# Performance work log

Hardware: AMD Instinct MI355X
Metric: run time of the kernel (lower is better)

Reference implementation:

```python
"""Hybrid chunk-causal encoder layer: parallel gated token mixers + SwiGLU FFN + per-layer input embeddings.

Inputs:
  x          (BATCH, SEQ, D_MODEL) float32   residual stream
  p          (DEPTH, BATCH, SEQ, PLE_DIM) float32  per-layer input embeddings
  positions  (BATCH, SEQ) int32              absolute frame positions (rotary)
  + per-layer weights stacked on a leading DEPTH axis.
Output:
  (BATCH, SEQ, D_MODEL) float32

Per layer:
  h  = RMSNorm_pre(x)
  z  = h @ W_in  -> [pool channels | q latent | kv latent | shared rope key]
  ya = PoolMixer(pool channels) @ W_up_pool     (multi-scale trailing means minus token)
  yb = MLA(q latent, kv latent, rope key) @ W_up_mla  (block-causal chunk mask)
  g  = sigmoid(h @ W_gate)  (one per-channel gate per branch)
  x += RMSNorm_post((g_a * ya + g_b * yb) @ W_out)
  x += RMSNorm_post(SwiGLU(RMSNorm_pre(x)))
  x += RMSNorm_post((p[i] @ W_ple_proj) * sigmoid(RMSNorm_pre(x) @ W_ple_gate))
"""
import jax, jax.numpy as jnp
from jax import lax

D_MODEL = 4096
BATCH = 1
SEQ = 8192
DEPTH = 1

CHUNK = 64
Q_BLOCK = 128
PLE_DIM = 256
EPS = 1e-6

POOL_WINDOWS = (2, 4, 8, 16)
POOL_GROUPS = len(POOL_WINDOWS)
POOL_WIDTH = D_MODEL // 2
POOL_GROUP_WIDTH = POOL_WIDTH // POOL_GROUPS

N_HEADS = 16
QK_NOPE_DIM = 128
QK_ROPE_DIM = 64
QK_DIM = QK_NOPE_DIM + QK_ROPE_DIM
V_HEAD_DIM = 128
MLA_WIDTH = N_HEADS * V_HEAD_DIM
Q_LORA_RANK = D_MODEL // 4
KV_LORA_RANK = 512
ROPE_THETA = 10000.0

IN_WIDTH = POOL_WIDTH + Q_LORA_RANK + KV_LORA_RANK + QK_ROPE_DIM
N_BRANCHES = 2

D_FF = -(-8 * D_MODEL // (3 * 256)) * 256


def rms_norm(x, g):
    xf = x.astype(jnp.float32)
    xf = xf * lax.rsqrt(jnp.mean(xf * xf, axis=-1, keepdims=True) + EPS)
    return (xf * g.astype(jnp.float32)).astype(x.dtype)


def rope_tables(positions):
    inv_freq = ROPE_THETA ** (-jnp.arange(0, QK_ROPE_DIM, 2, dtype=jnp.float32) / QK_ROPE_DIM)
    ang = positions.astype(jnp.float32)[..., None] * inv_freq
    return jnp.cos(ang), jnp.sin(ang)


def apply_rope(x, cos, sin):
    xf = x.astype(jnp.float32)
    x1, x2 = xf[..., :QK_ROPE_DIM // 2], xf[..., QK_ROPE_DIM // 2:]
    out = jnp.concatenate([x1 * cos - x2 * sin, x1 * sin + x2 * cos], axis=-1)
    return out.astype(x.dtype)


def pool_mixer(u, w_pool, pool_scale):
    b, s, _ = u.shape
    uf = u.astype(jnp.float32).reshape(b, s, POOL_GROUPS, POOL_GROUP_WIDTH)
    cs = jnp.pad(jnp.cumsum(uf, axis=1), ((0, 0), (1, 0), (0, 0), (0, 0)))
    t = jnp.arange(s)
    outs = []
    for g, w in enumerate(POOL_WINDOWS):
        start = jnp.maximum(t + 1 - w, 0)
        cnt = (t + 1 - start).astype(jnp.float32)[None, :, None]
        win_sum = cs[:, 1:, g] - cs[:, start, g]
        outs.append(win_sum / cnt - uf[:, :, g])
    pooled = jnp.stack(outs, axis=2).astype(u.dtype)
    mixed = jnp.einsum('bsgc,gcd->bsgd', pooled, w_pool)
    return mixed.reshape(b, s, POOL_WIDTH) * pool_scale


def mla_mixer(q_lat, kv_lat, k_rope, cos, sin, q_norm, kv_norm, w_q_b, w_kv_b):
    b, s, _ = q_lat.shape
    q = jnp.einsum('bsr,rhd->bshd', rms_norm(q_lat, q_norm), w_q_b)
    q_nope = q[..., :QK_NOPE_DIM]
    q_rope = apply_rope(q[..., QK_NOPE_DIM:], cos[:, :, None], sin[:, :, None])
    kv = jnp.einsum('bsr,rhd->bshd', rms_norm(kv_lat, kv_norm), w_kv_b)
    k_nope, v = kv[..., :QK_NOPE_DIM], kv[..., QK_NOPE_DIM:]
    k_rope = apply_rope(k_rope, cos, sin)
    scale = QK_DIM ** -0.5
    n_blocks = s // Q_BLOCK

    def to_blocks(a):
        return a.reshape(b, n_blocks, Q_BLOCK, *a.shape[2:]).swapaxes(0, 1)

    key_chunk = jnp.arange(s) // CHUNK
    q_starts = jnp.arange(n_blocks) * Q_BLOCK

    def attend(args):
        qn, qr, start = args
        sc = (jnp.einsum('bqhd,bkhd->bhqk', qn, k_nope, preferred_element_type=jnp.float32)
              + jnp.einsum('bqhd,bkd->bhqk', qr, k_rope, preferred_element_type=jnp.float32)) * scale
        q_chunk = (start + jnp.arange(Q_BLOCK)) // CHUNK
        mask = key_chunk[None, :] <= q_chunk[:, None]
        sc = jnp.where(mask[None, None], sc, -jnp.inf)
        pr = jax.nn.softmax(sc, axis=-1).astype(v.dtype)
        return jnp.einsum('bhqk,bkhd->bqhd', pr, v)

    out = lax.map(attend, (to_blocks(q_nope), to_blocks(q_rope), q_starts))
    return out.swapaxes(0, 1).reshape(b, s, MLA_WIDTH)


def setup_inputs(seed: int = 0) -> dict:
    key = jax.random.key(seed)
    ks = jax.random.split(key, 32)
    f32 = jnp.float32

    def dense(k, shape, fan_in):
        return jax.random.normal(k, shape, f32) * (fan_in ** -0.5)

    def gain(k, dim):
        return 1.0 + 0.1 * jax.random.normal(k, (DEPTH, dim), f32)

    offset = jax.random.randint(ks[2], (BATCH, 1), 0, 1024, dtype=jnp.int32)
    positions = offset + jnp.arange(SEQ, dtype=jnp.int32)[None, :]
    return {
        "x": jax.random.normal(ks[0], (BATCH, SEQ, D_MODEL), f32),
        "p": jax.random.normal(ks[1], (DEPTH, BATCH, SEQ, PLE_DIM), f32),
        "positions": positions,
        "norm_mix_pre": gain(ks[3], D_MODEL),
        "norm_mix_post": gain(ks[4], D_MODEL),
        "w_in": dense(ks[5], (DEPTH, D_MODEL, IN_WIDTH), D_MODEL),
        "q_norm": gain(ks[6], Q_LORA_RANK),
        "kv_norm": gain(ks[7], KV_LORA_RANK),
        "w_q_b": dense(ks[8], (DEPTH, Q_LORA_RANK, N_HEADS, QK_DIM), Q_LORA_RANK),
        "w_kv_b": dense(ks[9], (DEPTH, KV_LORA_RANK, N_HEADS, QK_NOPE_DIM + V_HEAD_DIM), KV_LORA_RANK),
        "w_pool": dense(ks[10], (DEPTH, POOL_GROUPS, POOL_GROUP_WIDTH, POOL_GROUP_WIDTH), POOL_GROUP_WIDTH),
        "pool_scale": gain(ks[11], POOL_WIDTH),
        "w_up_pool": dense(ks[12], (DEPTH, POOL_WIDTH, D_MODEL), POOL_WIDTH),
        "w_up_mla": dense(ks[13], (DEPTH, MLA_WIDTH, D_MODEL), MLA_WIDTH),
        "w_branch_gate": dense(ks[14], (DEPTH, D_MODEL, N_BRANCHES, D_MODEL), D_MODEL),
        "w_out": dense(ks[15], (DEPTH, D_MODEL, D_MODEL), D_MODEL),
        "norm_ffn_pre": gain(ks[16], D_MODEL),
        "norm_ffn_post": gain(ks[17], D_MODEL),
        "w_ffn_gate": dense(ks[18], (DEPTH, D_MODEL, D_FF), D_MODEL),
        "w_ffn_up": dense(ks[19], (DEPTH, D_MODEL, D_FF), D_MODEL),
        "w_ffn_down": dense(ks[20], (DEPTH, D_FF, D_MODEL), D_FF),
        "norm_ple_pre": gain(ks[21], D_MODEL),
        "w_ple_gate": dense(ks[22], (DEPTH, D_MODEL, D_MODEL), D_MODEL),
        "w_ple_proj": dense(ks[23], (DEPTH, PLE_DIM, D_MODEL), PLE_DIM),
        "norm_ple_post": gain(ks[24], D_MODEL),
    }


def reference(x, p, positions, norm_mix_pre, norm_mix_post, w_in, q_norm, kv_norm, w_q_b, w_kv_b,
              w_pool, pool_scale, w_up_pool, w_up_mla, w_branch_gate, w_out, norm_ffn_pre,
              norm_ffn_post, w_ffn_gate, w_ffn_up, w_ffn_down, norm_ple_pre, w_ple_gate,
              w_ple_proj, norm_ple_post):
    cos, sin = rope_tables(positions)
    o1 = POOL_WIDTH
    o2 = o1 + Q_LORA_RANK
    o3 = o2 + KV_LORA_RANK
    for i in range(DEPTH):
        h = rms_norm(x, norm_mix_pre[i])
        z = jnp.einsum('bsd,de->bse', h, w_in[i])
        u_pool, q_lat, kv_lat, k_rope = z[..., :o1], z[..., o1:o2], z[..., o2:o3], z[..., o3:]
        ya = jnp.einsum('bsc,cd->bsd', pool_mixer(u_pool, w_pool[i], pool_scale[i]), w_up_pool[i])
        yb = jnp.einsum('bsc,cd->bsd',
                        mla_mixer(q_lat, kv_lat, k_rope, cos, sin, q_norm[i], kv_norm[i],
                                  w_q_b[i], w_kv_b[i]),
                        w_up_mla[i])
        gates = jax.nn.sigmoid(jnp.einsum('bsd,dge->bsge', h, w_branch_gate[i]))
        merged = gates[:, :, 0] * ya + gates[:, :, 1] * yb
        mix = jnp.einsum('bsd,de->bse', merged, w_out[i])
        x = x + rms_norm(mix, norm_mix_post[i])
        h2 = rms_norm(x, norm_ffn_pre[i])
        act = jax.nn.silu(jnp.einsum('bsd,df->bsf', h2, w_ffn_gate[i])) * jnp.einsum('bsd,df->bsf', h2, w_ffn_up[i])
        ffn = jnp.einsum('bsf,fd->bsd', act, w_ffn_down[i])
        x = x + rms_norm(ffn, norm_ffn_post[i])
        gate = jax.nn.sigmoid(jnp.einsum('bsd,de->bse', rms_norm(x, norm_ple_pre[i]), w_ple_gate[i]))
        pe = jnp.einsum('bsr,rd->bsd', p[i].astype(x.dtype), w_ple_proj[i])
        x = x + rms_norm(pe * gate, norm_ple_post[i])
    return x
```

## Files before the change

kernel.hip:

```cpp
#include <hip/hip_runtime.h>
#include <cstdio>
#include <cstdint>

namespace pg8 {
#define PG8_LAS __attribute__((address_space(3)))
typedef unsigned short bf16_t;
typedef short bf16x8 __attribute__((ext_vector_type(8)));
typedef float f32x4 __attribute__((ext_vector_type(4)));
typedef unsigned u32x4 __attribute__((ext_vector_type(4)));
typedef unsigned u32x2 __attribute__((ext_vector_type(2)));
constexpr int BM = 256, BK = 64, HALF = 128, HTB = HALF * BK * 2  , STAGE_BYTES = 8 * HTB, NXCD = 8, WGM = 8;

__host__ __device__ __forceinline__ int lds_byte(int r, int c) { const int st = (r >> 4) * 2 + (c >> 5), rr = r & 15, cc = c & 31, ob = rr * 64 + cc * 2; return st * 1024 + (ob ^ (((ob >> 9) & 1) << 5)); }
__host__ __device__ __forceinline__ void stage_rc(int b, int& R, int& C) { const int st = b / 1024, sb = b % 1024, swz = sb ^ (((sb >> 9) & 1) << 5); R = (st >> 1) * 16 + swz / 64; C = (st & 1) * 32 + (swz % 64) / 2; }
__host__ __device__ __forceinline__ int perm32(int rho) { const int n = rho >> 4, i = rho & 15; return 8 * (i >> 2) + 4 * n + (i & 3); }

struct Unit { int pm, pn; };
struct Gemm { const bf16_t* A; const bf16_t* Bt; int M, N, K, lda, ldb; };

struct StaticOrder {
    int nM, nN, nwg, G, c;
    __host__ __device__ void init(int M, int N, int G_, int c_) { nM = M / BM; nN = N / BM; nwg = nM * nN; G = G_; c = c_; }
    __host__ __device__ bool next(int i, Unit& u) const {
        const long L = (long)i * G + c; if (L >= nwg) return false;
// ... 354 lines not shown
}
__device__ __forceinline__ void attn_unit(ATT_LAS char* lds, const bf16* Q, const bf16* KV, const bf16* KRP, bf16* O, int h, int qb) {
    int tz = threadIdx.x; asm volatile("" : "+v"(tz));
    const int tid = tz, wid = __builtin_amdgcn_readfirstlane(tid >> 6), lane = tid & 63, r32 = lane & 31, hi = lane >> 5;
    const int ntw = 4 * qb + (wid >> 1) + 1, NT = 4 * qb + 4;
    bf16x8 qr[12];
    { const bf16* qrow = Q + (size_t)(qb * 256 + wid * 32 + r32) * 3072 + h * 192;
#pragma unroll
      for (int d0 = 0; d0 < 8; ++d0) qr[d0] = *(const bf16x8*)(qrow + d0 * 16 + hi * 8);
#pragma unroll
      for (int d0 = 0; d0 < 4; ++d0) qr[8 + d0] = *(const bf16x8*)(qrow + 128 + d0 * 16 + hi * 8); }
    ATT_LAS float* ws = (ATT_LAS float*)(lds + OFF_WS) + wid * 64; ATT_LAS float* li_l = ws; ATT_LAS float* al_l = ws + 32;
    float m_reg = -1e30f, l_reg = 0.f; f32x16 o[4] = {};
    unsigned offKN[2], offV[2], offKR;
#pragma unroll
    for (int i = 0; i < 2; ++i) { const int p = (wid * 2 + i) * 64 + lane; const int row = p >> 4, j = (p & 15) ^ (row & 15); offKN[i] = (unsigned)(row * 4096 + j * 8) * 2u;
        const int sub = p >> 5, q = p & 31, kk = (sub >> 2) * 8 + (q >> 2), col = (sub & 3) * 32 + (q & 3) * 8, key = (kk & ~0xC) | ((kk & 4) << 1) | ((kk & 8) >> 1);
        offV[i] = (unsigned)(key * 4096 + 128 + col) * 2u; }
    { const int p = wid * 64 + lane, row = p >> 3, j = (p & 7) ^ ((row >> 1) & 7); offKR = (unsigned)(row * 64 + j * 8) * 2u; }
    const int vb0 = (int)(uintptr_t)(lds + OFF_V) + v_rd_base(lane);
    const char* kvh = (const char*)(KV + h * 256);
#define ATT_GLDS(g, l) __builtin_amdgcn_global_load_lds((const unsigned*)(g), (ATT_LAS unsigned*)(l), 16, 0, 0)
#define ATT_DMA(bf, t) do { const char* kb_ = kvh + (size_t)(t) * (64 * 4096 * 2); const char* rb_ = (const char*)KRP + (size_t)(t) * (64 * 64 * 2);             \
        ATT_GLDS(kb_ + offKN[0], lds + OFF_KN + (bf) * SHM_KN + (wid * 2 + 0) * 1024); ATT_GLDS(kb_ + offKN[1], lds + OFF_KN + (bf) * SHM_KN + (wid * 2 + 1) * 1024); \
        ATT_GLDS(kb_ + offV[0], lds + OFF_V + (bf) * SHM_V + (wid * 2 + 0) * 1024); ATT_GLDS(kb_ + offV[1], lds + OFF_V + (bf) * SHM_V + (wid * 2 + 1) * 1024);       \
        ATT_GLDS(rb_ + offKR, lds + OFF_KR + (bf) * SHM_KR + wid * 1024); } while (0)
#define ATT_RESC(a) do { if (__any((a) < 1.f)) { if (hi == 0) al_l[r32] = (a); asm volatile("s_waitcnt lgkmcnt(0)" ::: "memory");              \
        _Pragma("unroll") for (int d_ = 0; d_ < 4; ++d_) _Pragma("unroll") for (int r = 0; r < 16; ++r) o[d_][r] *= al_l[crow(r, hi)]; } } while (0)
#define ATT_STEP(B, t) do { if ((t) + 1 < NT) ATT_DMA((B) ^ 1, (t) + 1);                                          \
        if ((t) < ntw) { f32x16 p0, p1; float mn, alpha; bf16x8 pa0, pa1, pa2, pa3;                               \
            qkt<B>(p0, p1, lds, r32, hi, qr); partialSM(p0, p1, m_reg, mn, alpha); ATT_RESC(alpha);              \
            finishSM(p0, p1, alpha, l_reg, pa0, pa1, pa2, pa3); SBAR(); pv_tile<B>(o, vb0, pa0, pa1, pa2, pa3); } \
        asm volatile("s_waitcnt vmcnt(0)" ::: "memory"); __syncthreads(); } while (0)
    ATT_DMA(0, 0); asm volatile("s_waitcnt vmcnt(0)" ::: "memory"); __syncthreads();
    for (int t = 0; t < NT; t += 2) { ATT_STEP(0, t); ATT_STEP(1, t + 1); }
    if (hi == 0) li_l[r32] = l_reg; asm volatile("s_waitcnt lgkmcnt(0)" ::: "memory");
    bf16* Ow = O + (size_t)(qb * 256 + wid * 32) * 2048 + h * 128;
#pragma unroll
    for (int r = 0; r < 16; ++r) { const int orow = crow(r, hi); const float rl = __builtin_amdgcn_rcpf(li_l[orow]);
#pragma unroll
        for (int d0 = 0; d0 < 4; ++d0) { const float v = o[d0][r] * rl; const float vn = __shfl_xor(v, 1);
            if ((r32 & 1) == 0) *(unsigned*)(Ow + (size_t)orow * 2048 + d0 * 32 + r32) = cvtpk(v, vn); } }
    __syncthreads();
#undef ATT_GLDS
#undef ATT_DMA
#undef ATT_RESC
#undef ATT_STEP
}
#undef SBAR
}

constexpr int NWAVES = 8;
constexpr int S_ = 8192, D_ = 4096, NZ = 3840, INW = 3648, NGATE = 8192, N1 = NZ + NGATE, PW = 2048, QLAT = 1024, KVLAT = 512, KROPE = 64;
constexpr int O1 = 2048, O2 = 3072, O3 = 3584;
constexpr int NHEAD = 16, NQ = 3072, NKV = 4096, MLAW = 2048, FF = 11008, NF1 = 2 * FF, PLE = 256;
constexpr float EPS = 1e-6f;
constexpr size_t MiB = 1u << 20;
constexpr size_t WS_CTL = 0, CTL_ZERO_BYTES = 1 * MiB;
constexpr size_t WS_W1 = 2 * MiB, WS_WPOOL = 96 * MiB, WS_WQ = 98 * MiB, WS_WKV = 104 * MiB, WS_WUPA = 108 * MiB, WS_WUPB = 124 * MiB, WS_WOUT = 140 * MiB,
                 WS_WF1 = 172 * MiB, WS_WF2 = 344 * MiB, WS_WPG = 430 * MiB, WS_WPP = 462 * MiB;
constexpr size_t WS_RA = 464 * MiB;
constexpr size_t WS_Z = 592 * MiB;
constexpr size_t WS_POOLED = 652 * MiB;
constexpr size_t WS_TMP = 592 * MiB;
constexpr size_t WS_RC = 720 * MiB;
constexpr size_t WS_Q = 784 * MiB, WS_KV = 832 * MiB, WS_MIXED = 896 * MiB, WS_MLAO = 928 * MiB;
constexpr size_t WS_ACT = 784 * MiB;
constexpr size_t WS_PBF = 960 * MiB, WS_COS = 964 * MiB, WS_SIN = 965 * MiB, WS_KROPE = 966 * MiB, WS_RSTD = 967 * MiB, WS_END = 968 * MiB;
static_assert(WS_ACT + (size_t)S_ * FF * 2 <= WS_PBF && WS_W1 + (size_t)N1 * D_ * 2 <= WS_WPOOL && WS_WF1 + (size_t)NF1 * D_ * 2 <= WS_WF2 && WS_WF2 + (size_t)D_ * FF * 2 <= WS_WPG, "d_ws map");
constexpr int CW_BAR = 4096;
constexpr int RING_BYTES = 131072, LDSCTL_OFF = RING_BYTES, MISC_OFF = LDSCTL_OFF + 320, LDS_BYTES = 147456;
static_assert(att::ATT_LDS_BYTES <= RING_BYTES, "attention LDS");

#define GAS __attribute__((address_space(1)))
#define LAS __attribute__((address_space(3)))
typedef unsigned short bf16;
typedef unsigned v4u __attribute__((ext_vector_type(4)));
typedef unsigned v2u __attribute__((ext_vector_type(2)));
typedef float f32x4 __attribute__((ext_vector_type(4)));
typedef GAS unsigned gu32;
#define RLX_AGENT __ATOMIC_RELAXED, __HIP_MEMORY_SCOPE_AGENT
#define LDS_WAIT() asm volatile("s_waitcnt lgkmcnt(0)" ::: "memory")
__device__ __forceinline__ unsigned f2bf(float f) { unsigned u = __builtin_bit_cast(unsigned, f); return (u + 0x7fffu + ((u >> 16) & 1u)) >> 16; }
__device__ __forceinline__ unsigned pk2(float lo, float hi) { return f2bf(lo) | (f2bf(hi) << 16); }
__device__ __forceinline__ float bflo(unsigned w) { return __uint_as_float(w << 16); }
__device__ __forceinline__ float bfhi(unsigned w) { return __uint_as_float(w & 0xffff0000u); }

#define XB_TMO      128
#define XB_XCNT(j)  (256  + 64 * (j))
#define XB_XSUB(j)  (1280 + 64 * (j))
#define XB_XGEN(j)  (2304 + 64 * (j))
#define XB_TOP      3328
#define XB_TOPGEN   3392
#define XCD_BAR_WORDS 3456
#define XB_SPIN_CAP (1u << 18)
__device__ __forceinline__ unsigned xb_ld(unsigned* p)              { return __hip_atomic_load(p, __ATOMIC_RELAXED, __HIP_MEMORY_SCOPE_AGENT); }
__device__ __forceinline__ unsigned xb_add(unsigned* p, unsigned v) { return __hip_atomic_fetch_add(p, v, __ATOMIC_RELAXED, __HIP_MEMORY_SCOPE_AGENT); }
__device__ __forceinline__ unsigned xb_xcc_id() { return (unsigned)__builtin_amdgcn_s_getreg((3 << 11) | 20) & 0xFu; }
#define XB_SPIN(cond, bar) do { unsigned _sp = 0; while (cond) { __builtin_amdgcn_s_sleep(1); \
    if ((++_sp & 255u) == 0u) { if (xb_ld(&(bar)[XB_TMO])) break; if (_sp > XB_SPIN_CAP) { atomicAdd(&(bar)[XB_TMO], 1u); break; } } } } while (0)
struct XcdBarrier { unsigned* bar; unsigned x; volatile LAS unsigned* st; };
__device__ __forceinline__ XcdBarrier xcd_barrier_post(unsigned* bar, volatile LAS unsigned* st) {
    XcdBarrier b; b.bar = bar; b.x = xb_xcc_id(); b.st = st;
    if (threadIdx.x == 0) (void)xb_add(&bar[XB_XCNT(b.x)], 1u);
    return b;
}
__device__ __forceinline__ void xcd_barrier_complete(unsigned* bar, unsigned x, unsigned& nloc, unsigned& nx) {
    const unsigned G = gridDim.x * gridDim.y * gridDim.z;
    unsigned sum, cnt, mine, sp = 0u;
    for (;;) {
        sum = 0u; cnt = 0u; mine = 0u;
#pragma unroll
        for (unsigned j = 0; j < 16; ++j) { const unsigned c = xb_ld(&bar[XB_XCNT(j)]); sum += c; cnt += (c > 0u) ? 1u : 0u; mine = (j == x) ? c : mine; }
        if (sum == G) break;
        __builtin_amdgcn_s_sleep(1);
        if ((++sp & 255u) == 0u) { if (xb_ld(&bar[XB_TMO])) break; if (sp > XB_SPIN_CAP) { atomicAdd(&bar[XB_TMO], 1u); break; } }
    }
    nloc = mine > 0u ? mine : 1u; nx = cnt > 0u ? cnt : 1u;
}
__device__ __forceinline__ void xcd_barrier(const XcdBarrier& b) {
    asm volatile("s_waitcnt vmcnt(0)" ::: "memory");
    __syncthreads();
    if (threadIdx.x == 0) {
        unsigned* bar = b.bar;
        __builtin_amdgcn_s_waitcnt(0);
        unsigned nloc = b.st[0], nx = b.st[1];
        if (nloc == 0u) { xcd_barrier_complete(bar, b.x, nloc, nx); b.st[0] = nloc; b.st[1] = nx; }
        const unsigned old = xb_add(&bar[XB_XSUB(b.x)], 1u);
        const unsigned gen = old / nloc;
        if (old + 1u == (gen + 1u) * nloc) {
            __builtin_amdgcn_fence(__ATOMIC_RELEASE, "agent");
            asm volatile("s_waitcnt vmcnt(0)" ::: "memory");
            const unsigned og = xb_add(&bar[XB_TOP], 1u);
            const unsigned tg = og / nx;
            if (og + 1u == (tg + 1u) * nx) xb_add(&bar[XB_TOPGEN], 1u);
            else XB_SPIN(xb_ld(&bar[XB_TOPGEN]) == tg, bar);
            __builtin_amdgcn_fence(__ATOMIC_ACQUIRE, "agent");
            xb_add(&bar[XB_XGEN(b.x)], 1u);
            asm volatile("s_waitcnt vmcnt(0)" ::: "memory");
        } else {
            XB_SPIN(xb_ld(&bar[XB_XGEN(b.x)]) == gen, bar);
            __builtin_amdgcn_fence(__ATOMIC_ACQUIRE, "agent");
            asm volatile("s_waitcnt vmcnt(0)" ::: "memory");
        }
    }
    __syncthreads();
}

__device__ __forceinline__ float wave_sum(float v) {
#pragma unroll
    for (int o = 1; o < 64; o <<= 1) v += __shfl_xor(v, o);
    return v;
}
struct TDesc { const float* src; const float* kscale; bf16* drow; int ldw, k0, perm; };
__device__ __forceinline__ TDesc tp_resolve(const float* W, const float* W2, const float* kscale, bf16* WT, int K, int Nd, int ldw, int kind, int item, int lane) {
    const int nblk = Nd / 64, kb = item / nblk, nb = item - kb * nblk, k0 = 64 * kb, n0 = 64 * nb;
    const int r = lane >> 4, c4 = (lane & 15) * 4;
    TDesc d; const float* src;
    if (kind == 1) { const int n = n0 + c4, q = n >> 3, s = (n >> 2) & 1; src = (s ? W2 : W) + 4 * q; }
    else src = W + n0 + c4;
    d.src = src + (size_t)(k0 + 2 * r) * ldw; d.kscale = kscale; d.drow = WT + (size_t)(n0 + lane) * K + k0; d.ldw = ldw; d.k0 = k0; d.perm = (kind == 2 && (nb % 3) == 2) ? 1 : 0;
    return d;
}
__device__ __forceinline__ void tp_load(const TDesc& d, f32x4 (&v)[16]) {
#pragma unroll
    for (int i = 0; i < 16; ++i) v[i] = *(const GAS f32x4*)(d.src + (size_t)(8 * (i >> 1) + (i & 1)) * d.ldw);
}
__device__ __forceinline__ void tp_finish(const TDesc& d, f32x4 (&v)[16], LAS unsigned* scr, int lane) {
    const int r = lane >> 4, c4 = (lane & 15) * 4;
    if (d.kscale) {
#pragma unroll
        for (int i = 0; i < 16; ++i) v[i] = v[i] * d.kscale[d.k0 + 8 * (i >> 1) + 2 * r + (i & 1)];
    }
#pragma unroll
    for (int m = 0; m < 8; ++m) { const f32x4 a = v[2 * m], b = v[2 * m + 1]; v4u w; w.x = pg8::cvt_pk_bf16(a.x, b.x); w.y = pg8::cvt_pk_bf16(a.y, b.y); w.z = pg8::cvt_pk_bf16(a.z, b.z); w.w = pg8::cvt_pk_bf16(a.w, b.w);
        *(LAS v4u*)(scr + (4 * m + r) * 68 + c4) = w; }
    LDS_WAIT(); asm volatile("" ::: "memory");
    const int ncol = d.perm ? 32 * (lane & 1) + (lane >> 1) : lane;
#pragma unroll
    for (int kc = 0; kc < 8; ++kc) { const LAS unsigned* s = scr + (4 * kc) * 68 + ncol; v4u o; o.x = s[0]; o.y = s[68]; o.z = s[136]; o.w = s[204]; *(GAS v4u*)(d.drow + 8 * kc) = o; }
    LDS_WAIT(); asm volatile("" ::: "memory");
}

struct Args { const float* in[25]; const int* pos; float* out; unsigned char* ws; };
__device__ __forceinline__ unsigned long long karg_u64(int off) { auto kp = (const __attribute__((address_space(4))) unsigned char*)__builtin_amdgcn_kernarg_segment_ptr(); asm volatile("" : "+s"(kp));
    return *(const __attribute__((address_space(4))) unsigned long long*)(kp + off); }

#define ROWF_LD4(base, i, h) (*(const GAS f32x4*)((const GAS char*)(base) + ((i) >> 1) * 4096 + lo32 + ((i) & 1) * 2048 + (h) * 16))
#define ROWF_ST4(base, i, h) (*(GAS f32x4*)((GAS char*)(base) + ((i) >> 1) * 4096 + lo32 + ((i) & 1) * 2048 + (h) * 16))
#define ROWB_LD8(base, i) (*(const GAS v4u*)((const GAS char*)(base) + ((i) >> 2) * 4096 + lo16 + ((i) & 3) * 1024))
#define ROWB_ST8(base, i) (*(GAS v4u*)((GAS char*)(base) + ((i) >> 2) * 4096 + lo16 + ((i) & 3) * 1024))
#define GAIN_LD4(gl, i, h) (*(const LAS f32x4*)((const LAS char*)(gl) + (i) * 2048 + lo32 + (h) * 16))
__device__ __forceinline__ float sq4(f32x4 a) { return (a.x * a.x + a.y * a.y) + (a.z * a.z + a.w * a.w); }
template <bool HN>
__device__ __forceinline__ void norm_row(const bf16* y, const float* xi, float* xo, const LAS float* g1, const LAS float* g2, bf16* hn, int lane) {
    const unsigned lo32 = (unsigned)lane * 32u, lo16 = (unsigned)lane * 16u;
    f32x4 v[16]; float ss = 0.f;
#pragma unroll
    for (int i = 0; i < 8; ++i) { const v4u c = ROWB_LD8(y, i); v[2 * i] = (f32x4){bflo(c.x), bfhi(c.x), bflo(c.y), bfhi(c.y)}; v[2 * i + 1] = (f32x4){bflo(c.z), bfhi(c.z), bflo(c.w), bfhi(c.w)};
        ss += sq4(v[2 * i]) + sq4(v[2 * i + 1]); }
    const float rstd = 1.0f / sqrtf(wave_sum(ss) * (1.0f / D_) + EPS);
    float s2 = 0.f;
#pragma unroll
    for (int i = 0; i < 8; ++i)
#pragma unroll
        for (int h = 0; h < 2; ++h) { const f32x4 xv = ROWF_LD4(xi, i, h), gv = GAIN_LD4(g1, i, h); v[2 * i + h] = xv + v[2 * i + h] * rstd * gv; s2 += sq4(v[2 * i + h]); }
#pragma unroll
    for (int i = 0; i < 8; ++i)
#pragma unroll
        for (int h = 0; h < 2; ++h) ROWF_ST4(xo, i, h) = v[2 * i + h];
    if constexpr (HN) {
        const float rstd2 = 1.0f / sqrtf(wave_sum(s2) * (1.0f / D_) + EPS);
#pragma unroll
        for (int i = 0; i < 8; ++i) { const f32x4 a = v[2 * i] * rstd2 * GAIN_LD4(g2, i, 0), b = v[2 * i + 1] * rstd2 * GAIN_LD4(g2, i, 1);
            v4u w; w.x = pk2(a.x, a.y); w.y = pk2(a.z, a.w); w.z = pk2(b.x, b.y); w.w = pk2(b.z, b.w); ROWB_ST8(hn, i) = w; }
    }
}
__device__ __forceinline__ void prenorm_row(const float* xrow, const LAS float* g, bf16* hn, int lane) {
    const unsigned lo32 = (unsigned)lane * 32u, lo16 = (unsigned)lane * 16u;
    f32x4 v[16]; float ss = 0.f;
#pragma unroll
    for (int i = 0; i < 8; ++i)
#pragma unroll
        for (int h = 0; h < 2; ++h) { v[2 * i + h] = ROWF_LD4(xrow, i, h); ss += sq4(v[2 * i + h]); }
    const float rstd = 1.0f / sqrtf(wave_sum(ss) * (1.0f / D_) + EPS);
#pragma unroll
    for (int i = 0; i < 8; ++i) { const f32x4 a = v[2 * i] * rstd * GAIN_LD4(g, i, 0), b = v[2 * i + 1] * rstd * GAIN_LD4(g, i, 1);
        v4u w; w.x = pk2(a.x, a.y); w.y = pk2(a.z, a.w); w.z = pk2(b.x, b.y); w.w = pk2(b.z, b.w); ROWB_ST8(hn, i) = w; }
}
__device__ __forceinline__ void stage_gain(LAS unsigned char* lds, int off, const float* g, int tid) {
    for (int i = tid; i < D_ / 4; i += NWAVES * 64) *(LAS f32x4*)(lds + off + i * 16) = *(const GAS f32x4*)(g + i * 4);
}

#ifndef PHASE_MASK
#define PHASE_MASK 0xFFFF
#endif
#define PH(k) constexpr ((PHASE_MASK >> (k)) & 1)
#ifndef REP_PHASE
#define REP_PHASE -1
#endif
#define NREP(k) (((k) == REP_PHASE) ? 2 : 1)
__global__ void __launch_bounds__(NWAVES * 64, 2) fwd_kernel(Args args) {
    extern __shared__ __attribute__((aligned(16))) unsigned char lds_raw[];
    LAS unsigned char* lds = (LAS unsigned char*)lds_raw;
    volatile LAS unsigned* MISC = (volatile LAS unsigned*)(lds + MISC_OFF);
    const int tid = threadIdx.x, lane = tid & 63, wave = __builtin_amdgcn_readfirstlane(tid >> 6);
    const int G = gridDim.x, bx = blockIdx.x;
    const int vcu = (G % 8 == 0) ? (bx % 8) * (G / 8) + bx / 8 : bx;
    const int gw = vcu * NWAVES + wave, NGW = G * NWAVES;
    (void)args;
#define INP(i) ((const float*)(const GAS float*)karg_u64(8 * (i)))
#define WSB ((unsigned char*)(GAS unsigned char*)karg_u64(216))
#define OUTP ((float*)(GAS float*)karg_u64(208))
    for (int u = tid; u < (LDS_BYTES - LDSCTL_OFF) / 4; u += NWAVES * 64) ((LAS unsigned*)(lds + LDSCTL_OFF))[u] = 0u;
    __syncthreads();
    XcdBarrier bar = xcd_barrier_post((unsigned*)(WSB + WS_CTL) + CW_BAR, MISC + 8);
#define GRID_BAR() xcd_barrier(bar)

#define WSP(T, off) ((T*)(WSB + (off)))
    constexpr int I_IN = (D_ / 64) * (INW / 64), I_G = (D_ / 64) * (NGATE / 64), I_POOL1 = (512 / 64) * (512 / 64), I_Q = (QLAT / 64) * (NQ / 64), I_KV = (KVLAT / 64) * (NKV / 64),
                  I_UP = (PW / 64) * (D_ / 64), I_OUT = (D_ / 64) * (D_ / 64), I_F1 = (D_ / 64) * (NF1 / 64), I_F2 = (FF / 64) * (D_ / 64), I_PG = I_OUT, I_PP = (PLE / 64) * (D_ / 64);
    constexpr int NW1 = I_G + I_IN, NITEMS = NW1 + 4 * I_POOL1 + I_Q + I_KV + 2 * I_UP + I_OUT + I_F1 + I_F2 + I_PG + I_PP;
    const bool split = (G == 256); const int NGEMM = split ? 216 : G;
#define TP_RESOLVE(it_, d_) do { int r = (it_); const float* W; const float* W2 = nullptr; const float* ks = nullptr; bf16* WT; int K, Nd, ldw, kind = 0;                    \
            if (r < I_G) { W = INP(14); WT = WSP(bf16, WS_W1) + (size_t)NZ * D_; K = D_; Nd = NGATE; ldw = NGATE; }                                                      \
            else if ((r -= I_G) < I_IN) { W = INP(5); WT = WSP(bf16, WS_W1); K = D_; Nd = INW; ldw = INW; }                                                              \
            else if ((r -= I_IN) < I_F1) { W = INP(18); W2 = INP(19); WT = WSP(bf16, WS_WF1); K = D_; Nd = NF1; ldw = FF; kind = 1; }                                    \
            else if ((r -= I_F1) < I_F2) { W = INP(20); WT = WSP(bf16, WS_WF2); K = FF; Nd = D_; ldw = D_; }                                                             \
            else if ((r -= I_F2) < I_OUT) { W = INP(15); WT = WSP(bf16, WS_WOUT); K = D_; Nd = D_; ldw = D_; }                                                           \
            else if ((r -= I_OUT) < I_PG) { W = INP(22); WT = WSP(bf16, WS_WPG); K = D_; Nd = D_; ldw = D_; }                                                            \
            else if ((r -= I_PG) < I_UP) { W = INP(12); WT = WSP(bf16, WS_WUPA); K = PW; Nd = D_; ldw = D_; }                                                            \
            else if ((r -= I_UP) < I_UP) { W = INP(13); WT = WSP(bf16, WS_WUPB); K = MLAW; Nd = D_; ldw = D_; }                                                          \
            else if ((r -= I_UP) < I_Q) { W = INP(8); ks = INP(6); WT = WSP(bf16, WS_WQ); K = QLAT; Nd = NQ; ldw = NQ; kind = 2; }                                       \
            else if ((r -= I_Q) < I_KV) { W = INP(9); ks = INP(7); WT = WSP(bf16, WS_WKV); K = KVLAT; Nd = NKV; ldw = NKV; }                                             \
            else if ((r -= I_KV) < I_PP) { W = INP(23); WT = WSP(bf16, WS_WPP); K = PLE; Nd = D_; ldw = D_; }                                                            \
            else { r -= I_PP; const int g = r / I_POOL1; r -= g * I_POOL1; W = INP(10) + (size_t)g * 512 * 512; WT = WSP(bf16, WS_WPOOL) + (size_t)g * 512 * 512; K = 512; Nd = 512; ldw = 512; } \
            d_ = tp_resolve(W, W2, ks, WT, K, Nd, ldw, kind, r, lane); } while (0)
#define CONVERT_ITEMS(lo_, hi_, widx_, nw_) do { LAS unsigned* scr = (LAS unsigned*)(lds + wave * 16384); const int hi = (hi_), nw = (nw_);                                       \
          TDesc d0, d1; f32x4 va[16], vb[16]; int it = (lo_) + (widx_);                                                                                                  \
          if (it < hi) { TP_RESOLVE(it, d0); tp_load(d0, va); }                                                                                                            \
          while (it < hi) {                                                                                                                                                \
              const int it1 = it + nw, it2 = it1 + nw; const bool h1 = it1 < hi, h2 = it2 < hi;                                                                            \
              if (h1) { TP_RESOLVE(it1, d1); tp_load(d1, vb); }                                                                                                            \
              tp_finish(d0, va, scr, lane);                                                                                                                                \
              if (h2) { TP_RESOLVE(it2, d0); tp_load(d0, va); }                                                                                                            \
              if (h1) tp_finish(d1, vb, scr, lane);                                                                                                                        \
              it = it2; } } while (0)
#pragma unroll 1
    for (int rep_ = 0; rep_ < NREP(0); ++rep_) {
    if PH(0) {
        CONVERT_ITEMS(0, split ? NW1 : NITEMS, gw, NGW);
        { bf16* W1 = WSP(bf16, WS_W1); const int nchunk = (NZ - INW) * D_ / 8; for (int i = gw * 64 + lane; i < nchunk; i += NGW * 64) *(GAS v4u*)(W1 + (size_t)INW * D_ + (size_t)i * 8) = (v4u){0u, 0u, 0u, 0u}; }
        { __syncthreads(); stage_gain(lds, 0, INP(3), tid); __syncthreads();
          const float* x = INP(0); bf16* RC = WSP(bf16, WS_RC);
          for (int m = gw; m < S_; m += NGW) { asm volatile("" ::: "memory"); prenorm_row(x + (size_t)m * D_, (const LAS float*)lds, RC + (size_t)m * D_, lane); } }
        { const float* p = INP(1); bf16* PBF = WSP(bf16, WS_PBF); const int nchunk = S_ * PLE / 8; for (int i = gw * 64 + lane; i < nchunk; i += NGW * 64) { const f32x4 a = *(const GAS f32x4*)(p + (size_t)i * 8), b = *(const GAS f32x4*)(p + (size_t)i * 8 + 4);
            v4u o; o.x = pk2(a.x, a.y); o.y = pk2(a.z, a.w); o.z = pk2(b.x, b.y); o.w = pk2(b.z, b.w); *(GAS v4u*)(PBF + (size_t)i * 8) = o; } }
        { const int* positions = (const int*)(const GAS int*)karg_u64(200); float* COST = WSP(float, WS_COS); float* SINT = WSP(float, WS_SIN);
        for (int i = gw * 64 + lane; i < S_ * 32; i += NGW * 64) { const int s = i >> 5, k = i & 31; const float inv = powf(10000.0f, -(float)(2 * k) / 64.0f); const float ang = (float)positions[s] * inv;
            COST[i] = cosf(ang); SINT[i] = sinf(ang); } }
    }
    GRID_BAR();
    }

#pragma unroll 1
    for (int rep_ = 0; rep_ < NREP(1); ++rep_) {
    if PH(1) { if (bx < NGEMM) { pg8::Gemm g{WSP(bf16, WS_RC), WSP(bf16, WS_W1), S_, N1, D_, D_, D_}; pg8::StaticOrder so; so.init(S_, N1, NGEMM, bx); pg8::EpiZG E{WSP(bf16, WS_Z), WSP(bf16, WS_RA)};
      pg8::gemm_phase<pg8::EpiZG, pg8::StaticOrder, true, true>(lds, g, so, E); }
      else { CONVERT_ITEMS(NW1, NITEMS, (bx - NGEMM) * NWAVES + wave, (G - NGEMM) * NWAVES); } }
    GRID_BAR();
    }

#pragma unroll 1
    for (int rep_ = 0; rep_ < NREP(2); ++rep_) {
    if PH(2) {
        const bf16* Z = WSP(bf16, WS_Z); bf16* POOLED = WSP(bf16, WS_POOLED);
        for (int it = gw; it < S_ * 4; it += NGW) { const int t = it >> 2, g = it & 3, w = 2 << g; const int cnt = (t + 1 < w) ? t + 1 : w;
            const bf16* zp = Z + (size_t)t * NZ + g * 512 + lane * 8;
            float a[8];
            const v4u c0 = *(const GAS v4u*)zp;
            a[0] = bflo(c0.x); a[1] = bfhi(c0.x); a[2] = bflo(c0.y); a[3] = bfhi(c0.y); a[4] = bflo(c0.z); a[5] = bfhi(c0.z); a[6] = bflo(c0.w); a[7] = bfhi(c0.w);
            float u0[8];
#pragma unroll
            for (int e = 0; e < 8; ++e) u0[e] = a[e];
            for (int j = 1; j < cnt; ++j) { const v4u c = *(const GAS v4u*)(zp - (size_t)j * NZ);
                a[0] += bflo(c.x); a[1] += bfhi(c.x); a[2] += bflo(c.y); a[3] += bfhi(c.y); a[4] += bflo(c.z); a[5] += bfhi(c.z); a[6] += bflo(c.w); a[7] += bfhi(c.w); }
            const float ic = 1.0f / (float)cnt;
            v4u o; o.x = pk2(a[0] * ic - u0[0], a[1] * ic - u0[1]); o.y = pk2(a[2] * ic - u0[2], a[3] * ic - u0[3]); o.z = pk2(a[4] * ic - u0[4], a[5] * ic - u0[5]); o.w = pk2(a[6] * ic - u0[6], a[7] * ic - u0[7]);
            *(GAS v4u*)(POOLED + (size_t)t * PW + g * 512 + lane * 8) = o; }
        float* RSTDQ = WSP(float, WS_RSTD); float* RSTDKV = RSTDQ + S_; const float* COST = WSP(float, WS_COS); const float* SINT = WSP(float, WS_SIN); bf16* KRP = WSP(bf16, WS_KROPE);
        for (int m = gw; m < S_; m += NGW) { const bf16* zr = Z + (size_t)m * NZ;
            const v4u q0 = *(const GAS v4u*)(zr + O1 + lane * 8), q1 = *(const GAS v4u*)(zr + O1 + 512 + lane * 8), k0 = *(const GAS v4u*)(zr + O2 + lane * 8);
            float sq = 0.f, sk = 0.f;
#define SQ8(c, acc_) do { float t_; t_ = bflo(c.x); acc_ += t_ * t_; t_ = bfhi(c.x); acc_ += t_ * t_; t_ = bflo(c.y); acc_ += t_ * t_; t_ = bfhi(c.y); acc_ += t_ * t_; \
                           t_ = bflo(c.z); acc_ += t_ * t_; t_ = bfhi(c.z); acc_ += t_ * t_; t_ = bflo(c.w); acc_ += t_ * t_; t_ = bfhi(c.w); acc_ += t_ * t_; } while (0)
            SQ8(q0, sq); SQ8(q1, sq); SQ8(k0, sk);
#undef SQ8
            sq = wave_sum(sq); sk = wave_sum(sk);
            if (lane == 0) { RSTDQ[m] = 1.0f / sqrtf(sq * (1.0f / QLAT) + EPS); RSTDKV[m] = 1.0f / sqrtf(sk * (1.0f / KVLAT) + EPS); }
            if (lane < 32) { const float x1 = __uint_as_float((unsigned)zr[O3 + lane] << 16), x2 = __uint_as_float((unsigned)zr[O3 + 32 + lane] << 16);
                const float cs = COST[m * 32 + lane], sn = SINT[m * 32 + lane];
                *(GAS unsigned*)(KRP + (size_t)m * 64 + 2 * lane) = pk2(x1 * cs - x2 * sn, x1 * sn + x2 * cs); } }
    }
    GRID_BAR();
    }

#pragma unroll 1
    for (int rep_ = 0; rep_ < NREP(3); ++rep_) {
    if PH(3) {
#pragma unroll 1
        for (int g = 0; g < 4; ++g) { pg8::Gemm gm{WSP(bf16, WS_POOLED) + g * 512, WSP(bf16, WS_WPOOL) + (size_t)g * 512 * 512, S_, 512, 512, PW, 512}; pg8::StaticOrder so; so.init(S_, 512, G, (bx + 64 * g) % G);
            pg8::EpiBf16Scale E{WSP(bf16, WS_MIXED) + g * 512, PW, INP(11) + g * 512, nullptr};
            pg8::gemm_phase<pg8::EpiBf16Scale, pg8::StaticOrder, true, true>(lds, gm, so, E); }
        { pg8::Gemm gm{WSP(bf16, WS_Z) + O1, WSP(bf16, WS_WQ), S_, NQ, QLAT, NZ, QLAT}; pg8::StaticOrder so; so.init(S_, NQ, G, bx); pg8::EpiQ E{WSP(bf16, WS_Q), WSP(float, WS_RSTD), WSP(float, WS_COS), WSP(float, WS_SIN)};
          pg8::gemm_phase<pg8::EpiQ, pg8::StaticOrder, true, true>(lds, gm, so, E); }
        { pg8::Gemm gm{WSP(bf16, WS_Z) + O2, WSP(bf16, WS_WKV), S_, NKV, KVLAT, NZ, KVLAT}; pg8::StaticOrder so; so.init(S_, NKV, G, bx); pg8::EpiBf16Scale E{WSP(bf16, WS_KV), NKV, nullptr, WSP(float, WS_RSTD) + S_};
          pg8::gemm_phase<pg8::EpiBf16Scale, pg8::StaticOrder, true, true>(lds, gm, so, E); }
    }
    GRID_BAR();
    }

#pragma unroll 1
    for (int rep_ = 0; rep_ < NREP(4); ++rep_) {
    if PH(4) { const bf16* QB = WSP(bf16, WS_Q); const bf16* KVB = WSP(bf16, WS_KV); const bf16* KRP = WSP(bf16, WS_KROPE); bf16* MLAO = WSP(bf16, WS_MLAO);
      for (int pr = bx; pr < 256; pr += G) { const int j = pr >> 3, h = (pr & 7) + 8 * (j >> 4), ql = j & 15;
#pragma unroll 1
        for (int half = 0; half < 2; ++half) att::attn_unit((ATT_LAS char*)lds, QB, KVB, KRP, MLAO, h, half == 0 ? 31 - ql : ql); } }
    GRID_BAR();
    }

#pragma unroll 1
    for (int rep_ = 0; rep_ < NREP(5); ++rep_) {
    if PH(5) { pg8::Gemm gm{WSP(bf16, WS_MIXED), WSP(bf16, WS_WUPA), S_, D_, PW, PW, PW}; pg8::StaticOrder so; so.init(S_, D_, G, bx); pg8::EpiGateMulBf16 E{WSP(bf16, WS_TMP), WSP(bf16, WS_RA)};
      pg8::gemm_phase<pg8::EpiGateMulBf16, pg8::StaticOrder, true, true>(lds, gm, so, E); }
    if PH(5) { pg8::Gemm gm{WSP(bf16, WS_MLAO), WSP(bf16, WS_WUPB), S_, D_, MLAW, MLAW, MLAW}; pg8::StaticOrder so; so.init(S_, D_, G, bx); pg8::EpiGateAddBf16 E{WSP(bf16, WS_RC), WSP(bf16, WS_TMP), WSP(bf16, WS_RA) + D_};
      pg8::gemm_phase<pg8::EpiGateAddBf16, pg8::StaticOrder, true, true>(lds, gm, so, E); }
    GRID_BAR();
    }

#pragma unroll 1
    for (int rep_ = 0; rep_ < NREP(6); ++rep_) {
    if PH(6) { pg8::Gemm gm{WSP(bf16, WS_RC), WSP(bf16, WS_WOUT), S_, D_, D_, D_, D_}; pg8::StaticOrder so; so.init(S_, D_, G, bx); pg8::EpiBf16Scale E{WSP(bf16, WS_RA), D_, nullptr, nullptr};
      pg8::gemm_phase<pg8::EpiBf16Scale, pg8::StaticOrder, true, true>(lds, gm, so, E); }
    GRID_BAR();
    }

#pragma unroll 1
    for (int rep_ = 0; rep_ < NREP(7); ++rep_) {
    if PH(7) { stage_gain(lds, 0, INP(4), tid); stage_gain(lds, 16384, INP(16), tid); __syncthreads();
      const bf16* RAF = WSP(bf16, WS_RA); const float* x = INP(0); float* out = OUTP; bf16* RC = WSP(bf16, WS_RC);
      for (int m = gw; m < S_; m += NGW) { asm volatile("" ::: "memory");   norm_row<true>(RAF + (size_t)m * D_, x + (size_t)m * D_, out + (size_t)m * D_, (const LAS float*)lds, (const LAS float*)(lds + 16384), RC + (size_t)m * D_, lane); } }
    GRID_BAR();
    }

#pragma unroll 1
    for (int rep_ = 0; rep_ < NREP(8); ++rep_) {
    if PH(8) { pg8::Gemm gm{WSP(bf16, WS_RC), WSP(bf16, WS_WF1), S_, NF1, D_, D_, D_}; pg8::StaticOrder so; so.init(S_, NF1, G, bx); pg8::EpiSwiGLU E{WSP(bf16, WS_ACT)};
      pg8::gemm_phase<pg8::EpiSwiGLU, pg8::StaticOrder, true, true>(lds, gm, so, E); }
    GRID_BAR();
    }

#pragma unroll 1
    for (int rep_ = 0; rep_ < NREP(9); ++rep_) {
    if PH(9) { pg8::Gemm gm{WSP(bf16, WS_ACT), WSP(bf16, WS_WF2), S_, D_, FF, FF, FF}; pg8::StaticOrder so; so.init(S_, D_, G, bx); pg8::EpiBf16Scale E{WSP(bf16, WS_RA), D_, nullptr, nullptr};
      pg8::gemm_phase<pg8::EpiBf16Scale, pg8::StaticOrder, true, true>(lds, gm, so, E); }
    GRID_BAR();
    }

#pragma unroll 1
    for (int rep_ = 0; rep_ < NREP(10); ++rep_) {
    if PH(10) { stage_gain(lds, 0, INP(17), tid); stage_gain(lds, 16384, INP(21), tid); __syncthreads();
      const bf16* RAF = WSP(bf16, WS_RA); float* out = OUTP; bf16* RC = WSP(bf16, WS_RC);
      for (int m = gw; m < S_; m += NGW) { asm volatile("" ::: "memory");   norm_row<true>(RAF + (size_t)m * D_, out + (size_t)m * D_, out + (size_t)m * D_, (const LAS float*)lds, (const LAS float*)(lds + 16384), RC + (size_t)m * D_, lane); } }
    GRID_BAR();
    }

#pragma unroll 1
    for (int rep_ = 0; rep_ < NREP(11); ++rep_) {
    if PH(11) { pg8::Gemm gm{WSP(bf16, WS_PBF), WSP(bf16, WS_WPP), S_, D_, PLE, PLE, PLE}; pg8::StaticOrder so; so.init(S_, D_, G, bx); pg8::EpiBf16Scale E{WSP(bf16, WS_TMP), D_, nullptr, nullptr};
      pg8::gemm_phase<pg8::EpiBf16Scale, pg8::StaticOrder, true, true>(lds, gm, so, E); }
    if PH(11) { pg8::Gemm gm{WSP(bf16, WS_RC), WSP(bf16, WS_WPG), S_, D_, D_, D_, D_}; pg8::StaticOrder so; so.init(S_, D_, G, bx); pg8::EpiPle E{WSP(bf16, WS_TMP)};
      pg8::gemm_phase<pg8::EpiPle, pg8::StaticOrder, true, true>(lds, gm, so, E); }
    GRID_BAR();
    }

    if PH(12) { stage_gain(lds, 0, INP(24), tid); __syncthreads();
      const bf16* TMP = WSP(bf16, WS_TMP); float* out = OUTP;
      for (int m = gw; m < S_; m += NGW) { asm volatile("" ::: "memory");   norm_row<false>(TMP + (size_t)m * D_, out + (size_t)m * D_, out + (size_t)m * D_, (const LAS float*)lds, nullptr, nullptr, lane); } }
#undef TP_RESOLVE
#undef CONVERT_ITEMS
#undef GRID_BAR
}

extern "C" void kernel_launch(void* const* d_in, const int* in_sizes, int n_in, void* d_out, int out_size, void* d_ws, size_t ws_size, hipStream_t stream) {
    static int grid = 0;
    if (grid == 0) {
        if (n_in != 25 || in_sizes[0] != S_ * D_ || out_size != S_ * D_ || ws_size < WS_END) { fprintf(stderr, "kernel_launch: shape/workspace mismatch (n_in %d, in0 %d, out %d, ws %zu, need %zu); nothing launched\n", n_in, n_in > 0 ? in_sizes[0] : -1, out_size, ws_size, (size_t)WS_END); grid = -1; return; }
        int dev = 0, cus = 0, per_cu = 0;
        if (hipGetDevice(&dev) != hipSuccess || hipDeviceGetAttribute(&cus, hipDeviceAttributeMultiprocessorCount, dev) != hipSuccess) { fprintf(stderr, "kernel_launch: device query failed\n"); grid = -1; return; }
        if (hipFuncSetAttribute((const void*)fwd_kernel, hipFuncAttributeMaxDynamicSharedMemorySize, LDS_BYTES) != hipSuccess) { fprintf(stderr, "kernel_launch: hipFuncSetAttribute failed\n"); grid = -1; return; }
        if (hipOccupancyMaxActiveBlocksPerMultiprocessor(&per_cu, (const void*)fwd_kernel, NWAVES * 64, LDS_BYTES) != hipSuccess || per_cu < 1) fprintf(stderr, "kernel_launch: note: occupancy query reports %d blocks per CU\n", per_cu);
        (void)hipGetLastError();
        grid = cus;
    }
    if (grid < 0) return;
    if (hipMemsetAsync((char*)d_ws + WS_CTL, 0, CTL_ZERO_BYTES, stream) != hipSuccess) { fprintf(stderr, "kernel_launch: memset failed\n"); return; }
    Args a{};
    for (int i = 0; i < 25; ++i) a.in[i] = (const float*)d_in[i];
    a.pos = (const int*)d_in[2]; a.out = (float*)d_out; a.ws = (unsigned char*)d_ws;
    hipLaunchKernelGGL(fwd_kernel, dim3(grid), dim3(NWAVES * 64), LDS_BYTES, stream, a);
    const hipError_t le = hipPeekAtLastError();
    if (le != hipSuccess) fprintf(stderr, "kernel_launch: launch failed: %s\n", hipGetErrorName(le));
}
```

Before: 4.585 ms.

## Coalesce transposed weight stores and drop convert/GEMM overlap in first phase

The weight transpose-and-convert routine now writes each 64x64 tile with lanes split across 8 rows by 8 k-chunks, so every row receives contiguous 128-byte segments instead of each lane writing its own strided row. The earlier split mode, where on a 256-CU grid 40 blocks converted the remaining weights during the first GEMM phase, is removed. All weight conversion now happens in phase 0 with the FFN weights ordered first, and phase 1 runs the GEMM on the whole grid. This improves store coalescing but gives up overlapping part of the conversion with the first GEMM.

```diff
diff --git a/kernel.hip b/kernel.hip
--- a/kernel.hip
+++ b/kernel.hip
@@ -530,14 +530,14 @@
     for (int o = 1; o < 64; o <<= 1) v += __shfl_xor(v, o);
     return v;
 }
-struct TDesc { const float* src; const float* kscale; bf16* drow; int ldw, k0, perm; };
+struct TDesc { const float* src; const float* kscale; bf16* drow; int ldw, k0, perm, K; };
 __device__ __forceinline__ TDesc tp_resolve(const float* W, const float* W2, const float* kscale, bf16* WT, int K, int Nd, int ldw, int kind, int item, int lane) {
     const int nblk = Nd / 64, kb = item / nblk, nb = item - kb * nblk, k0 = 64 * kb, n0 = 64 * nb;
     const int r = lane >> 4, c4 = (lane & 15) * 4;
     TDesc d; const float* src;
     if (kind == 1) { const int n = n0 + c4, q = n >> 3, s = (n >> 2) & 1; src = (s ? W2 : W) + 4 * q; }
     else src = W + n0 + c4;
-    d.src = src + (size_t)(k0 + 2 * r) * ldw; d.kscale = kscale; d.drow = WT + (size_t)(n0 + lane) * K + k0; d.ldw = ldw; d.k0 = k0; d.perm = (kind == 2 && (nb % 3) == 2) ? 1 : 0;
+    d.src = src + (size_t)(k0 + 2 * r) * ldw; d.kscale = kscale; d.drow = WT + (size_t)(n0 + (lane >> 3)) * K + k0; d.K = K; d.ldw = ldw; d.k0 = k0; d.perm = (kind == 2 && (nb % 3) == 2) ? 1 : 0;
     return d;
 }
 __device__ __forceinline__ void tp_load(const TDesc& d, f32x4 (&v)[16]) {
@@ -554,9 +554,10 @@
     for (int m = 0; m < 8; ++m) { const f32x4 a = v[2 * m], b = v[2 * m + 1]; v4u w; w.x = pg8::cvt_pk_bf16(a.x, b.x); w.y = pg8::cvt_pk_bf16(a.y, b.y); w.z = pg8::cvt_pk_bf16(a.z, b.z); w.w = pg8::cvt_pk_bf16(a.w, b.w);
         *(LAS v4u*)(scr + (4 * m + r) * 68 + c4) = w; }
     LDS_WAIT(); asm volatile("" ::: "memory");
-    const int ncol = d.perm ? 32 * (lane & 1) + (lane >> 1) : lane;
-#pragma unroll
-    for (int kc = 0; kc < 8; ++kc) { const LAS unsigned* s = scr + (4 * kc) * 68 + ncol; v4u o; o.x = s[0]; o.y = s[68]; o.z = s[136]; o.w = s[204]; *(GAS v4u*)(d.drow + 8 * kc) = o; }
+    const int kc = lane & 7, nl = lane >> 3;
+#pragma unroll
+    for (int j = 0; j < 8; ++j) { const int n = nl + 8 * j, ncol = d.perm ? 32 * (n & 1) + (n >> 1) : n; const LAS unsigned* s = scr + (4 * kc) * 68 + ncol;
+        v4u o; o.x = s[0]; o.y = s[68]; o.z = s[136]; o.w = s[204]; *(GAS v4u*)(d.drow + (size_t)(8 * j) * d.K + 8 * kc) = o; }
     LDS_WAIT(); asm volatile("" ::: "memory");
 }
 
@@ -636,16 +637,19 @@
 #define GRID_BAR() xcd_barrier(bar)
 
 #define WSP(T, off) ((T*)(WSB + (off)))
-    constexpr int I_IN = (D_ / 64) * (INW / 64), I_G = (D_ / 64) * (NGATE / 64), I_POOL1 = (512 / 64) * (512 / 64), I_Q = (QLAT / 64) * (NQ / 64), I_KV = (KVLAT / 64) * (NKV / 64),
-                  I_UP = (PW / 64) * (D_ / 64), I_OUT = (D_ / 64) * (D_ / 64), I_F1 = (D_ / 64) * (NF1 / 64), I_F2 = (FF / 64) * (D_ / 64), I_PG = I_OUT, I_PP = (PLE / 64) * (D_ / 64);
-    constexpr int NW1 = I_G + I_IN, NITEMS = NW1 + 4 * I_POOL1 + I_Q + I_KV + 2 * I_UP + I_OUT + I_F1 + I_F2 + I_PG + I_PP;
-    const bool split = (G == 256); const int NGEMM = split ? 216 : G;
+#pragma unroll 1
+    for (int rep_ = 0; rep_ < NREP(0); ++rep_) {
+    if PH(0) {
+        LAS unsigned* scr = (LAS unsigned*)(lds + wave * 16384);
+        constexpr int I_IN = (D_ / 64) * (INW / 64), I_G = (D_ / 64) * (NGATE / 64), I_POOL1 = (512 / 64) * (512 / 64), I_Q = (QLAT / 64) * (NQ / 64), I_KV = (KVLAT / 64) * (NKV / 64),
+                      I_UP = (PW / 64) * (D_ / 64), I_OUT = (D_ / 64) * (D_ / 64), I_F1 = (D_ / 64) * (NF1 / 64), I_F2 = (FF / 64) * (D_ / 64), I_PG = I_OUT, I_PP = (PLE / 64) * (D_ / 64);
+        constexpr int NITEMS = I_IN + I_G + 4 * I_POOL1 + I_Q + I_KV + 2 * I_UP + I_OUT + I_F1 + I_F2 + I_PG + I_PP;
 #define TP_RESOLVE(it_, d_) do { int r = (it_); const float* W; const float* W2 = nullptr; const float* ks = nullptr; bf16* WT; int K, Nd, ldw, kind = 0;                    \
-            if (r < I_G) { W = INP(14); WT = WSP(bf16, WS_W1) + (size_t)NZ * D_; K = D_; Nd = NGATE; ldw = NGATE; }                                                      \
+            if (r < I_F1) { W = INP(18); W2 = INP(19); WT = WSP(bf16, WS_WF1); K = D_; Nd = NF1; ldw = FF; kind = 1; }                                                   \
+            else if ((r -= I_F1) < I_F2) { W = INP(20); WT = WSP(bf16, WS_WF2); K = FF; Nd = D_; ldw = D_; }                                                             \
+            else if ((r -= I_F2) < I_G) { W = INP(14); WT = WSP(bf16, WS_W1) + (size_t)NZ * D_; K = D_; Nd = NGATE; ldw = NGATE; }                                       \
             else if ((r -= I_G) < I_IN) { W = INP(5); WT = WSP(bf16, WS_W1); K = D_; Nd = INW; ldw = INW; }                                                              \
-            else if ((r -= I_IN) < I_F1) { W = INP(18); W2 = INP(19); WT = WSP(bf16, WS_WF1); K = D_; Nd = NF1; ldw = FF; kind = 1; }                                    \
-            else if ((r -= I_F1) < I_F2) { W = INP(20); WT = WSP(bf16, WS_WF2); K = FF; Nd = D_; ldw = D_; }                                                             \
-            else if ((r -= I_F2) < I_OUT) { W = INP(15); WT = WSP(bf16, WS_WOUT); K = D_; Nd = D_; ldw = D_; }                                                           \
+            else if ((r -= I_IN) < I_OUT) { W = INP(15); WT = WSP(bf16, WS_WOUT); K = D_; Nd = D_; ldw = D_; }                                                           \
             else if ((r -= I_OUT) < I_PG) { W = INP(22); WT = WSP(bf16, WS_WPG); K = D_; Nd = D_; ldw = D_; }                                                            \
             else if ((r -= I_PG) < I_UP) { W = INP(12); WT = WSP(bf16, WS_WUPA); K = PW; Nd = D_; ldw = D_; }                                                            \
             else if ((r -= I_UP) < I_UP) { W = INP(13); WT = WSP(bf16, WS_WUPB); K = MLAW; Nd = D_; ldw = D_; }                                                          \
@@ -654,20 +658,16 @@
             else if ((r -= I_KV) < I_PP) { W = INP(23); WT = WSP(bf16, WS_WPP); K = PLE; Nd = D_; ldw = D_; }                                                            \
             else { r -= I_PP; const int g = r / I_POOL1; r -= g * I_POOL1; W = INP(10) + (size_t)g * 512 * 512; WT = WSP(bf16, WS_WPOOL) + (size_t)g * 512 * 512; K = 512; Nd = 512; ldw = 512; } \
             d_ = tp_resolve(W, W2, ks, WT, K, Nd, ldw, kind, r, lane); } while (0)
-#define CONVERT_ITEMS(lo_, hi_, widx_, nw_) do { LAS unsigned* scr = (LAS unsigned*)(lds + wave * 16384); const int hi = (hi_), nw = (nw_);                                       \
-          TDesc d0, d1; f32x4 va[16], vb[16]; int it = (lo_) + (widx_);                                                                                                  \
-          if (it < hi) { TP_RESOLVE(it, d0); tp_load(d0, va); }                                                                                                            \
-          while (it < hi) {                                                                                                                                                \
-              const int it1 = it + nw, it2 = it1 + nw; const bool h1 = it1 < hi, h2 = it2 < hi;                                                                            \
-              if (h1) { TP_RESOLVE(it1, d1); tp_load(d1, vb); }                                                                                                            \
-              tp_finish(d0, va, scr, lane);                                                                                                                                \
-              if (h2) { TP_RESOLVE(it2, d0); tp_load(d0, va); }                                                                                                            \
-              if (h1) tp_finish(d1, vb, scr, lane);                                                                                                                        \
-              it = it2; } } while (0)
-#pragma unroll 1
-    for (int rep_ = 0; rep_ < NREP(0); ++rep_) {
-    if PH(0) {
-        CONVERT_ITEMS(0, split ? NW1 : NITEMS, gw, NGW);
+        { TDesc d0, d1; f32x4 va[16], vb[16]; int it = gw;
+          if (it < NITEMS) { TP_RESOLVE(it, d0); tp_load(d0, va); }
+          while (it < NITEMS) {
+              const int it1 = it + NGW, it2 = it1 + NGW; const bool h1 = it1 < NITEMS, h2 = it2 < NITEMS;
+              if (h1) { TP_RESOLVE(it1, d1); tp_load(d1, vb); }
+              tp_finish(d0, va, scr, lane);
+              if (h2) { TP_RESOLVE(it2, d0); tp_load(d0, va); }
+              if (h1) tp_finish(d1, vb, scr, lane);
+              it = it2; } }
+#undef TP_RESOLVE
         { bf16* W1 = WSP(bf16, WS_W1); const int nchunk = (NZ - INW) * D_ / 8; for (int i = gw * 64 + lane; i < nchunk; i += NGW * 64) *(GAS v4u*)(W1 + (size_t)INW * D_ + (size_t)i * 8) = (v4u){0u, 0u, 0u, 0u}; }
         { __syncthreads(); stage_gain(lds, 0, INP(3), tid); __syncthreads();
           const float* x = INP(0); bf16* RC = WSP(bf16, WS_RC);
@@ -683,9 +683,8 @@
 
 #pragma unroll 1
     for (int rep_ = 0; rep_ < NREP(1); ++rep_) {
-    if PH(1) { if (bx < NGEMM) { pg8::Gemm g{WSP(bf16, WS_RC), WSP(bf16, WS_W1), S_, N1, D_, D_, D_}; pg8::StaticOrder so; so.init(S_, N1, NGEMM, bx); pg8::EpiZG E{WSP(bf16, WS_Z), WSP(bf16, WS_RA)};
+    if PH(1) { pg8::Gemm g{WSP(bf16, WS_RC), WSP(bf16, WS_W1), S_, N1, D_, D_, D_}; pg8::StaticOrder so; so.init(S_, N1, G, bx); pg8::EpiZG E{WSP(bf16, WS_Z), WSP(bf16, WS_RA)};
       pg8::gemm_phase<pg8::EpiZG, pg8::StaticOrder, true, true>(lds, g, so, E); }
-      else { CONVERT_ITEMS(NW1, NITEMS, (bx - NGEMM) * NWAVES + wave, (G - NGEMM) * NWAVES); } }
     GRID_BAR();
     }
 
@@ -805,8 +804,6 @@
     if PH(12) { stage_gain(lds, 0, INP(24), tid); __syncthreads();
       const bf16* TMP = WSP(bf16, WS_TMP); float* out = OUTP;
       for (int m = gw; m < S_; m += NGW) { asm volatile("" ::: "memory");   norm_row<false>(TMP + (size_t)m * D_, out + (size_t)m * D_, out + (size_t)m * D_, (const LAS float*)lds, nullptr, nullptr, lane); } }
-#undef TP_RESOLVE
-#undef CONVERT_ITEMS
 #undef GRID_BAR
 }
 
```

Result: faster. 4.145 ms (-9.6%).
